# Kernel optimization log

Measured on AMD Instinct MI355X. Metric: run time of the kernel, lower is better.

The kernel has to match this reference:

```python
"""Two-layer hybrid decoder trunk (YOCO-style dual path).

Layer 1 (self-decoder, mixer A): sandwich-RMSNorm around one mixer sub-layer whose
single combined input projection feeds (i) a chunked gated linear attention branch
(GLA, 4 heads, low-rank data-dependent forget gate) and (ii) a 4-head cross-attention
into 256 memory tokens; each branch is multiplied by its own SiLU gate path and the
concatenated branches go through one output projection.
Layer 2 (cross-decoder, mixer B): multi-head latent attention (low-rank q, low-rank
compressed KV latent + decoupled rotary key) whose K/V side is computed ONCE from the
residual stream after the last A layer and shared by every B layer; plus the same
memory cross-attention branch, SiLU gates, one output projection, sandwich norm.

Inputs: x (BATCH, SEQ, D_MODEL) f32, mem (BATCH, 256, D_MODEL) f32,
positions (BATCH, SEQ) int32, plus weights. Output: (BATCH, SEQ, D_MODEL).
"""
import jax, jax.numpy as jnp
from jax import lax
import numpy as np

D_MODEL = 2048
BATCH = 4
SEQ = 4096
DEPTH = 2

N_A_LAYERS = DEPTH // 2
N_B_LAYERS = DEPTH - N_A_LAYERS
N_MEM = 256
MEM_HEADS = 4
MEM_HEAD_DIM = D_MODEL // 16
MEM_WIDTH = MEM_HEADS * MEM_HEAD_DIM
BRANCH_WIDTH = D_MODEL - MEM_WIDTH
GLA_HEADS = 4
GLA_DV = BRANCH_WIDTH // GLA_HEADS
GLA_DK = GLA_DV // 2
GLA_GATE_RANK = 16
GLA_GATE_NORM = 16.0
GLA_CHUNK = 64
MLA_HEADS = 12
MLA_V_DIM = BRANCH_WIDTH // MLA_HEADS
MLA_NOPE_DIM = 128
MLA_ROPE_DIM = 64
MLA_Q_RANK = D_MODEL // 4
MLA_KV_RANK = D_MODEL // 4
ROPE_THETA = 10000.0
Q_BLOCK = 128
EPS = 1e-6

A_SPLITS = [GLA_HEADS * GLA_DK, GLA_HEADS * GLA_DK, BRANCH_WIDTH, GLA_GATE_RANK,
            BRANCH_WIDTH, MEM_WIDTH, MEM_WIDTH]
A_IN_WIDTH = sum(A_SPLITS)
B_SPLITS = [MLA_Q_RANK, BRANCH_WIDTH, MEM_WIDTH, MEM_WIDTH]
B_IN_WIDTH = sum(B_SPLITS)
MLA_QK_DIM = MLA_NOPE_DIM + MLA_ROPE_DIM


def _split(t, sizes):
    return jnp.split(t, list(np.cumsum(sizes)[:-1]), axis=-1)


def rmsnorm(x, g):
    xf = x.astype(jnp.float32)
    xf = xf * lax.rsqrt(jnp.mean(xf * xf, axis=-1, keepdims=True) + EPS)
    return (xf * g.astype(jnp.float32)).astype(x.dtype)


def rope(x, positions):
    r = x.shape[-1]
    freqs = ROPE_THETA ** (-jnp.arange(0, r, 2, dtype=jnp.float32) / r)
    ang = positions.astype(jnp.float32)[..., None] * freqs
    ang = ang.reshape(ang.shape[:2] + (1,) * (x.ndim - 3) + (r // 2,))
    cos, sin = jnp.cos(ang), jnp.sin(ang)
    xf = x.astype(jnp.float32)
    x1, x2 = xf[..., : r // 2], xf[..., r // 2:]
    return jnp.concatenate([x1 * cos - x2 * sin, x2 * cos + x1 * sin], axis=-1).astype(x.dtype)


def mem_attend(q, mem, mem_g, w_kv):
    b_, s_ = q.shape[:2]
    m_ = mem.shape[1]
    k, v = jnp.split(rmsnorm(mem, mem_g) @ w_kv, 2, axis=-1)
    k = k.reshape(b_, m_, MEM_HEADS, MEM_HEAD_DIM)
    v = v.reshape(b_, m_, MEM_HEADS, MEM_HEAD_DIM)
    qh = q.reshape(b_, s_, MEM_HEADS, MEM_HEAD_DIM)
    s = jnp.einsum('bshd,bmhd->bhsm', qh, k).astype(jnp.float32) * MEM_HEAD_DIM ** -0.5
    p = jax.nn.softmax(s, axis=-1).astype(v.dtype)
    return jnp.einsum('bhsm,bmhd->bshd', p, v).reshape(b_, s_, MEM_WIDTH)


def gla_chunked(q, k, v, log_a):
    b_, s_ = q.shape[:2]
    nc = s_ // GLA_CHUNK

    def to_chunks(t):
        return t.astype(jnp.float32).reshape(b_, nc, GLA_CHUNK, GLA_HEADS, t.shape[-1]).transpose(1, 0, 3, 2, 4)

    qc, kc, vc, gc = to_chunks(q), to_chunks(k), to_chunks(v), to_chunks(log_a)
    causal = jnp.tril(jnp.ones((GLA_CHUNK, GLA_CHUNK), dtype=bool))[None, None, :, :, None]

    def step(state, inp):
        qi, ki, vi, gi = inp
        cum = jnp.cumsum(gi, axis=2)
        o_inter = jnp.einsum('bhck,bhkv->bhcv', qi * jnp.exp(cum), state)
        diff = cum[:, :, :, None, :] - cum[:, :, None, :, :]
        decay = jnp.where(causal, jnp.exp(jnp.where(causal, diff, 0.0)), 0.0)
        attn = jnp.einsum('bhtk,bhsk,bhtsk->bhts', qi, ki, decay)
        o_intra = jnp.einsum('bhts,bhsv->bhtv', attn, vi)
        last = cum[:, :, -1:, :]
        state = jnp.exp(last[:, :, 0, :])[..., None] * state + jnp.einsum(
            'bhsk,bhsv->bhkv', ki * jnp.exp(last - cum), vi)
        return state, o_inter + o_intra

    s0 = jnp.zeros((b_, GLA_HEADS, GLA_DK, GLA_DV), jnp.float32)
    _, o = lax.scan(step, s0, (qc, kc, vc, gc))
    return o.transpose(1, 0, 3, 2, 4).reshape(b_, s_, GLA_HEADS, GLA_DV).astype(v.dtype)


def layer_a(x, mem, pre_g, w_in, w_g2, b_g, gla_g, mem_g, w_mem_kv, w_out, post_g):
    b_, s_ = x.shape[:2]
    h = rmsnorm(x, pre_g)
    q, k, v, g_lr, z, mq, mz = _split(h @ w_in, A_SPLITS)
    q = q.reshape(b_, s_, GLA_HEADS, GLA_DK) * GLA_DK ** -0.5
    k = k.reshape(b_, s_, GLA_HEADS, GLA_DK)
    v = v.reshape(b_, s_, GLA_HEADS, GLA_DV)
    log_a = jax.nn.log_sigmoid((g_lr @ w_g2 + b_g).astype(jnp.float32)) / GLA_GATE_NORM
    log_a = log_a.reshape(b_, s_, GLA_HEADS, GLA_DK)
    o = rmsnorm(gla_chunked(q, k, v, log_a), gla_g)
    gla_out = o.reshape(b_, s_, BRANCH_WIDTH) * jax.nn.silu(z)
    mem_out = mem_attend(mq, mem, mem_g, w_mem_kv) * jax.nn.silu(mz)
    y = jnp.concatenate([gla_out, mem_out], axis=-1) @ w_out
    return x + rmsnorm(y, post_g)


def shared_mla_kv(x, positions, kv_in_g, w_dkv, kv_g, w_uk, w_uv):
    b_, s_ = x.shape[:2]
    c, k_rope = _split(rmsnorm(x, kv_in_g) @ w_dkv, [MLA_KV_RANK, MLA_ROPE_DIM])
    c = rmsnorm(c, kv_g)
    k_nope = (c @ w_uk).reshape(b_, s_, MLA_HEADS, MLA_NOPE_DIM)
    v = (c @ w_uv).reshape(b_, s_, MLA_HEADS, MLA_V_DIM)
    k_rope = rope(k_rope, positions)
    return k_nope, k_rope, v


def mla_attention(q_nope, q_rope, k_nope, k_rope, v):
    b_, s_ = q_nope.shape[:2]
    nb = s_ // Q_BLOCK
    qn = q_nope.reshape(b_, nb, Q_BLOCK, MLA_HEADS, MLA_NOPE_DIM).transpose(1, 0, 3, 2, 4)
    qr = q_rope.reshape(b_, nb, Q_BLOCK, MLA_HEADS, MLA_ROPE_DIM).transpose(1, 0, 3, 2, 4)
    kpos = jnp.arange(s_)

    def block(args):
        qn_b, qr_b, start = args
        s = jnp.einsum('bhqd,bkhd->bhqk', qn_b, k_nope) + jnp.einsum('bhqr,bkr->bhqk', qr_b, k_rope)
        s = s.astype(jnp.float32) * MLA_QK_DIM ** -0.5
        qpos = start + jnp.arange(Q_BLOCK)
        s = jnp.where(kpos[None, :] <= qpos[:, None], s, -jnp.inf)
        p = jax.nn.softmax(s, axis=-1).astype(v.dtype)
        return jnp.einsum('bhqk,bkhd->bqhd', p, v)

    starts = jnp.arange(nb, dtype=jnp.int32) * Q_BLOCK
    o = lax.map(block, (qn, qr, starts))
    return o.transpose(1, 0, 2, 3, 4).reshape(b_, s_, MLA_HEADS, MLA_V_DIM)


def layer_b(x, mem, positions, k_nope, k_rope, v, pre_g, w_in, q_g, w_uq, mem_g, w_mem_kv, w_out, post_g):
    b_, s_ = x.shape[:2]
    h = rmsnorm(x, pre_g)
    cq, z, mq, mz = _split(h @ w_in, B_SPLITS)
    q = (rmsnorm(cq, q_g) @ w_uq).reshape(b_, s_, MLA_HEADS, MLA_QK_DIM)
    q_nope, q_rope = q[..., :MLA_NOPE_DIM], rope(q[..., MLA_NOPE_DIM:], positions)
    o = mla_attention(q_nope, q_rope, k_nope, k_rope, v)
    mla_out = o.reshape(b_, s_, BRANCH_WIDTH) * jax.nn.silu(z)
    mem_out = mem_attend(mq, mem, mem_g, w_mem_kv) * jax.nn.silu(mz)
    y = jnp.concatenate([mla_out, mem_out], axis=-1) @ w_out
    return x + rmsnorm(y, post_g)


def setup_inputs(seed: int = 0) -> dict:
    key = jax.random.key(seed)
    ks = jax.random.split(key, 32)
    f32 = jnp.float32

    def w(k, shape, fan_in):
        return jax.random.normal(k, shape, f32) * fan_in ** -0.5

    def gain(k, shape):
        return 1.0 + 0.05 * jax.random.normal(k, shape, f32)

    na, nbl = N_A_LAYERS, N_B_LAYERS
    return {
        'x': jax.random.normal(ks[0], (BATCH, SEQ, D_MODEL), f32),
        'mem': jax.random.normal(ks[1], (BATCH, N_MEM, D_MODEL), f32),
        'positions': (jax.random.randint(ks[2], (BATCH, 1), 0, 512, dtype=jnp.int32)
                      + jnp.arange(SEQ, dtype=jnp.int32)[None, :]),
        'a_pre_norm': gain(ks[3], (na, D_MODEL)),
        'a_w_in': w(ks[4], (na, D_MODEL, A_IN_WIDTH), D_MODEL),
        'a_w_g2': w(ks[5], (na, GLA_GATE_RANK, GLA_HEADS * GLA_DK), GLA_GATE_RANK),
        'a_b_g': 0.5 + 0.1 * jax.random.normal(ks[6], (na, GLA_HEADS * GLA_DK), f32),
        'a_gla_norm': gain(ks[7], (na, GLA_DV)),
        'a_mem_norm': gain(ks[8], (na, D_MODEL)),
        'a_w_mem_kv': w(ks[9], (na, D_MODEL, 2 * MEM_WIDTH), D_MODEL),
        'a_w_out': w(ks[10], (na, D_MODEL, D_MODEL), D_MODEL),
        'a_post_norm': gain(ks[11], (na, D_MODEL)),
        'kv_in_norm': gain(ks[12], (D_MODEL,)),
        'w_dkv': w(ks[13], (D_MODEL, MLA_KV_RANK + MLA_ROPE_DIM), D_MODEL),
        'kv_norm': gain(ks[14], (MLA_KV_RANK,)),
        'w_uk': w(ks[15], (MLA_KV_RANK, MLA_HEADS * MLA_NOPE_DIM), MLA_KV_RANK),
        'w_uv': w(ks[16], (MLA_KV_RANK, MLA_HEADS * MLA_V_DIM), MLA_KV_RANK),
        'b_pre_norm': gain(ks[17], (nbl, D_MODEL)),
        'b_w_in': w(ks[18], (nbl, D_MODEL, B_IN_WIDTH), D_MODEL),
        'b_q_norm': gain(ks[19], (nbl, MLA_Q_RANK)),
        'b_w_uq': w(ks[20], (nbl, MLA_Q_RANK, MLA_HEADS * MLA_QK_DIM), MLA_Q_RANK),
        'b_mem_norm': gain(ks[21], (nbl, D_MODEL)),
        'b_w_mem_kv': w(ks[22], (nbl, D_MODEL, 2 * MEM_WIDTH), D_MODEL),
        'b_w_out': w(ks[23], (nbl, D_MODEL, D_MODEL), D_MODEL),
        'b_post_norm': gain(ks[24], (nbl, D_MODEL)),
    }


def reference(x, mem, positions, a_pre_norm, a_w_in, a_w_g2, a_b_g, a_gla_norm, a_mem_norm,
              a_w_mem_kv, a_w_out, a_post_norm, kv_in_norm, w_dkv, kv_norm, w_uk, w_uv,
              b_pre_norm, b_w_in, b_q_norm, b_w_uq, b_mem_norm, b_w_mem_kv, b_w_out, b_post_norm):
    k_nope = k_rope = v_sh = None
    for i in range(DEPTH):
        if i < N_A_LAYERS:
            x = layer_a(x, mem, a_pre_norm[i], a_w_in[i], a_w_g2[i], a_b_g[i], a_gla_norm[i],
                        a_mem_norm[i], a_w_mem_kv[i], a_w_out[i], a_post_norm[i])
        else:
            j = i - N_A_LAYERS
            if j == 0:
                k_nope, k_rope, v_sh = shared_mla_kv(x, positions, kv_in_norm, w_dkv, kv_norm, w_uk, w_uv)
            x = layer_b(x, mem, positions, k_nope, k_rope, v_sh, b_pre_norm[j], b_w_in[j], b_q_norm[j],
                        b_w_uq[j], b_mem_norm[j], b_w_mem_kv[j], b_w_out[j], b_post_norm[j])
    return x
```

## Files before the change

kernel.hip:

```cpp
#include <hip/hip_runtime.h>
#include <hip/hip_cooperative_groups.h>
#include <cstdio>
namespace cg = cooperative_groups;

#define DI __device__ __forceinline__
#define LAS __attribute__((address_space(3)))
typedef unsigned short bf16_t;
typedef short bf16x8 __attribute__((ext_vector_type(8)));
typedef float f32x4 __attribute__((ext_vector_type(4)));
typedef float f32x2 __attribute__((ext_vector_type(2)));
typedef float f32x16 __attribute__((ext_vector_type(16)));
typedef unsigned u32x4 __attribute__((ext_vector_type(4)));
typedef unsigned u32x2 __attribute__((ext_vector_type(2)));
typedef __bf16 bf16nx2 __attribute__((ext_vector_type(2)));

constexpr int T = 16384, DM = 2048, SEQ = 4096;
constexpr int NTHR = 512;
constexpr int NA = 4352;
constexpr int A_Q = 0, A_K = 768, A_Z = 1536, A_MQ = 3072, A_MZ = 3584, A_G = 4096;
constexpr int NBI = 3840;
constexpr int B_CQ = 0, B_Z = 512, B_MQ = 2048, B_MZ = 2560, B_C = 3072, B_KR = 3584;
constexpr float LOG2E = 1.4426950408889634f;
constexpr float EPS = 1e-6f;

constexpr size_t al256(size_t x) { return (x + 255) & ~(size_t)255; }
constexpr size_t O_CTL = 0;
constexpr size_t CTL_BYTES = 16384;
constexpr size_t O_WA_IN = CTL_BYTES;
constexpr size_t O_WA_V = O_WA_IN + (size_t)NA * 2048 * 2;
constexpr size_t O_WA_OUT = O_WA_V + (size_t)1536 * 2048 * 2;
constexpr size_t O_WMK_A = O_WA_OUT + (size_t)2048 * 2048 * 2;
constexpr size_t O_WMV_A = O_WMK_A + (size_t)512 * 2048 * 2;
constexpr size_t O_WMK_B = O_WMV_A + (size_t)512 * 2048 * 2;
constexpr size_t O_WMV_B = O_WMK_B + (size_t)512 * 2048 * 2;
constexpr size_t O_WB_IN = O_WMV_B + (size_t)512 * 2048 * 2;
constexpr size_t O_WUK = O_WB_IN + (size_t)NBI * 2048 * 2;
constexpr size_t O_WUV = O_WUK + (size_t)1536 * 512 * 2;
constexpr size_t O_WUQ = O_WUV + (size_t)1536 * 512 * 2;
constexpr size_t O_WB_OUT = O_WUQ + (size_t)2304 * 512 * 2;
constexpr size_t O_MEMN = O_WB_OUT + (size_t)2048 * 2048 * 2;
constexpr size_t O_MEMK_A = O_MEMN + (size_t)1024 * 2048 * 2;
constexpr size_t O_MEMVT_A = O_MEMK_A + (size_t)1024 * 512 * 2;
constexpr size_t O_MEMK_B = O_MEMVT_A + (size_t)1024 * 512 * 2;
constexpr size_t O_MEMVT_B = O_MEMK_B + (size_t)1024 * 512 * 2;
constexpr size_t O_COS = O_MEMVT_B + (size_t)1024 * 512 * 2;
constexpr size_t O_SIN = O_COS + (size_t)T * 32 * 4;
constexpr size_t O_DVEC = O_SIN + (size_t)T * 32 * 4;
constexpr size_t O_H = O_DVEC + (size_t)1024 * 192 * 4;
constexpr size_t O_PROJ = O_H + (size_t)T * 2048 * 2;
constexpr size_t O_VT = O_PROJ + (size_t)T * NA * 2;
constexpr size_t O_ST = O_VT + (size_t)1536 * T * 2;
constexpr size_t O_Q = O_ST;
constexpr size_t O_KF = O_ST + (size_t)T * 2304 * 2;
constexpr size_t O_CN = O_ST + (size_t)1024 * 73728 * 2;
constexpr size_t O_CQN = O_CN + (size_t)T * 512 * 2;
constexpr size_t WS_END = O_CQN + (size_t)T * 512 * 2;
static_assert(WS_END <= (size_t)536870912, "workspace");
static_assert((size_t)T * 2304 * 2 * 2 <= (size_t)1024 * 73728 * 2, "Q+K fit");

DI float bf2f(bf16_t b) { return __uint_as_float(((unsigned)b) << 16); }
DI float bflo(unsigned u) { return __uint_as_float(u << 16); }
DI float bfhi(unsigned u) { return __uint_as_float(u & 0xffff0000u); }
DI unsigned pk2(float lo, float hi) { f32x2 v = {lo, hi}; bf16nx2 r = __builtin_convertvector(v, bf16nx2); return __builtin_bit_cast(unsigned, r); }
DI bf16_t f2bf(float x) { return (bf16_t)(pk2(x, 0.f) & 0xffffu); }
DI f32x4 ldnt_f4(const float* p) { return __builtin_nontemporal_load((const f32x4*)p); }
DI u32x2 ldnt_u2(const void* p) { return __builtin_nontemporal_load((const u32x2*)p); }
DI u32x4 ldnt_u4(const void* p) { return __builtin_nontemporal_load((const u32x4*)p); }
DI void stnt_f4(float* p, f32x4 v) { __builtin_nontemporal_store(v, (f32x4*)p); }
DI void stnt_u2(void* p, u32x2 v) { __builtin_nontemporal_store(v, (u32x2*)p); }
DI float wave_sum(float v) {
#pragma unroll
    for (int o = 32; o >= 1; o >>= 1) v += __shfl_xor(v, o, 64);
    return v;
}
DI float silu(float z) { return z / (1.f + __expf(-z)); }
DI int tokperm16(int p) { const int g = (p >> 2) & 3; const int g2 = (g == 1) ? 2 : (g == 2 ? 1 : g); return (p & ~12) | (g2 << 2); }

typedef const __attribute__((address_space(4))) unsigned char* kargp_t;
struct Ctx {
    kargp_t ka; float* out; unsigned char* ws; LAS unsigned char* lds;
    DI const float* in(int i) const { return *(const float* const __attribute__((address_space(4)))*)(ka + 8 * i); }
};

struct ConvJob { const float* src; const float* src2; const float* gain; const float* gain2; bf16_t* dst; int ldsrc, ldsrc2, K, rows, kind; };
DI ConvJob conv_job(const Ctx& c, int j) {
    ConvJob J; J.src2 = nullptr; J.gain2 = nullptr; J.ldsrc2 = 0;
    unsigned char* ws = c.ws;
    switch (j) {
    case 0: J = ConvJob{c.in(4), nullptr, c.in(3), nullptr, (bf16_t*)(ws + O_WA_IN), 5648, 0, 2048, NA, 0}; break;
    case 1: J = ConvJob{c.in(4), nullptr, c.in(3), nullptr, (bf16_t*)(ws + O_WA_V), 5648, 0, 2048, 1536, 1}; break;
    case 2: J = ConvJob{c.in(10), nullptr, nullptr, nullptr, (bf16_t*)(ws + O_WA_OUT), 2048, 0, 2048, 2048, 2}; break;
    case 3: J = ConvJob{c.in(9), nullptr, c.in(8), nullptr, (bf16_t*)(ws + O_WMK_A), 1024, 0, 2048, 512, 2}; break;
    case 4: J = ConvJob{c.in(9) + 512, nullptr, c.in(8), nullptr, (bf16_t*)(ws + O_WMV_A), 1024, 0, 2048, 512, 2}; break;
    case 5: J = ConvJob{c.in(22), nullptr, c.in(21), nullptr, (bf16_t*)(ws + O_WMK_B), 1024, 0, 2048, 512, 2}; break;
    case 6: J = ConvJob{c.in(22) + 512, nullptr, c.in(21), nullptr, (bf16_t*)(ws + O_WMV_B), 1024, 0, 2048, 512, 2}; break;
    case 7: J = ConvJob{c.in(18), c.in(13), c.in(17), c.in(12), (bf16_t*)(ws + O_WB_IN), 3072, 576, 2048, NBI, 3}; break;
    case 8: J = ConvJob{c.in(15), nullptr, c.in(14), nullptr, (bf16_t*)(ws + O_WUK), 1536, 0, 512, 1536, 2}; break;
    case 9: J = ConvJob{c.in(16), nullptr, c.in(14), nullptr, (bf16_t*)(ws + O_WUV), 1536, 0, 512, 1536, 2}; break;
    case 10: J = ConvJob{c.in(20), nullptr, c.in(19), nullptr, (bf16_t*)(ws + O_WUQ), 2304, 0, 512, 2304, 4}; break;
    default: J = ConvJob{c.in(23), nullptr, nullptr, nullptr, (bf16_t*)(ws + O_WB_OUT), 2048, 0, 2048, 2048, 2}; break;
    }
    return J;
}
constexpr int N_CONV_JOBS = 12;
DI int conv_tiles(int j) {
    switch (j) {
    case 0: return (NA / 64) * 16; case 1: return 24 * 16; case 2: return 32 * 16;
    case 3: case 4: case 5: case 6: return 8 * 16;
    case 7: return (NBI / 64) * 16; case 8: case 9: return 24 * 4; case 10: return 36 * 4; default: return 32 * 16;
    }
}
DI void conv_map(int kind, int n, int& col, float& scale, int& which) {
    which = 0; scale = 1.f; col = n;
    if (kind == 0) {
        if (n < 768) { col = n; scale = 0.07216878364870322f; }
        else if (n < 1536) col = n;
        else if (n < 3072) col = 3088 + (n - 1536);
        else if (n < 3584) { col = 4624 + (n - 3072); scale = 0.08838834764831845f * LOG2E; }
        else if (n < 4096) col = 5136 + (n - 3584);
        else if (n < 4112) col = 3072 + (n - 4096);
        else col = -1;
    } else if (kind == 1) { col = 1536 + n; }
    else if (kind == 3) {
        if (n < 3072) { col = n; if (n >= 2048 && n < 2560) scale = 0.08838834764831845f * LOG2E; }
        else if (n < 3648) { col = n - 3072; which = 1; }
        else col = -1;
    } else if (kind == 4) {
        scale = 0.07216878364870322f * LOG2E;
        const int hd = n / 192, off = n % 192;
        if (off < 128) col = n;
        else { const int p = off - 128, g = p >> 3, e = p & 7; col = hd * 192 + 128 + (e < 4 ? 4 * g + e : 32 + 4 * g + (e - 4)); }
    }
}
DI void conv_tile(const Ctx& c, const ConvJob& J, int tile) {
    const int tid = threadIdx.x;
    const int ktiles = J.K / 128;
    const int n0 = (tile / ktiles) * 64, k0 = (tile % ktiles) * 128;
    LAS bf16_t* sm = (LAS bf16_t*)c.lds;
    const int nq = (tid & 15) * 4, kq = tid >> 4;
    int col, which; float scale; conv_map(J.kind, n0 + nq, col, scale, which);
    const float* src = which ? J.src2 : J.src; const int ld = which ? J.ldsrc2 : J.ldsrc; const float* gain = which ? J.gain2 : J.gain;
    f32x4 v[4];
#pragma unroll
    for (int i = 0; i < 4; ++i) { const int k = k0 + kq + 32 * i; v[i] = (col >= 0) ? ldnt_f4(src + (size_t)k * ld + col) : (f32x4){0.f, 0.f, 0.f, 0.f}; }
#pragma unroll
    for (int i = 0; i < 4; ++i) { const int k = k0 + kq + 32 * i; const float g = (gain ? gain[k] : 1.f) * scale;
#pragma unroll
        for (int e = 0; e < 4; ++e) sm[(nq + e) * 136 + kq + 32 * i] = f2bf(v[i][e] * g); }
    __syncthreads();
#pragma unroll
    for (int i = 0; i < 2; ++i) { const int id = tid + 512 * i, row = id >> 4, ck = id & 15;
        const u32x4 w = *(const LAS u32x4*)(sm + row * 136 + ck * 8);
        *(u32x4*)(J.dst + (size_t)(n0 + row) * J.K + k0 + ck * 8) = w; }
    __syncthreads();
}
DI void norm_rows_f32(const float* src, bf16_t* dst, int nrows) {
    const int lane = threadIdx.x & 63, wv = threadIdx.x >> 6;
    for (int r = blockIdx.x * 8 + wv; r < nrows; r += gridDim.x * 8) {
        const float* p = src + (size_t)r * 2048;
        f32x4 a[8]; float ss = 0.f;
#pragma unroll
        for (int i = 0; i < 8; ++i) { a[i] = ldnt_f4(p + 4 * lane + 256 * i); ss += a[i][0] * a[i][0] + a[i][1] * a[i][1] + a[i][2] * a[i][2] + a[i][3] * a[i][3]; }
        ss = wave_sum(ss); const float rr = rsqrtf(ss * (1.f / 2048.f) + EPS);
#pragma unroll
        for (int i = 0; i < 8; ++i) { u32x2 w; w[0] = pk2(a[i][0] * rr, a[i][1] * rr); w[1] = pk2(a[i][2] * rr, a[i][3] * rr);
            *(u32x2*)(dst + (size_t)r * 2048 + 4 * lane + 256 * i) = w; }
    }
}
DI bool conv_deferred(int j) { return j == 2 || j == 8 || j == 9 || j == 10 || j == 11; }
DI void conv_fill(const Ctx& c, int units, int j_lo, int j_hi) {
    const int G = gridDim.x, r = units % G;
    int nidle = (r == 0) ? G : G - r, me = (r == 0) ? (int)blockIdx.x : (int)blockIdx.x - r;
    if (me < 0) return;
    int base = 0;
    for (int j = j_lo; j <= j_hi; ++j) {
        if (!conv_deferred(j)) continue;
        const int nt = conv_tiles(j); const ConvJob J = conv_job(c, j);
        int first = me - (base % nidle); if (first < 0) first += nidle;
        for (int t = first; t < nt; t += nidle) conv_tile(c, J, t);
        base += nt;
    }
}
DI void phase0(const Ctx& c) {
    int base = 0;
    for (int j = 0; j < N_CONV_JOBS; ++j) {
        if (conv_deferred(j)) continue;
        const int nt = conv_tiles(j); const ConvJob J = conv_job(c, j);
        int first = (int)blockIdx.x - (base % (int)gridDim.x); if (first < 0) first += gridDim.x;
        for (int t = first; t < nt; t += gridDim.x) conv_tile(c, J, t);
        base += nt;
    }
    norm_rows_f32(c.in(0), (bf16_t*)(c.ws + O_H), T);
    norm_rows_f32(c.in(1), (bf16_t*)(c.ws + O_MEMN), 1024);
}

namespace pg8 {
constexpr int BM = 256, BK = 64, HALF = 128, HTB = HALF * BK * 2, STAGE_BYTES = 8 * HTB, NXCD = 8, WGM = 8;
DI int lds_byte(int r, int c) { const int st = (r >> 4) * 2 + (c >> 5), rr = r & 15, cc = c & 31, ob = rr * 64 + cc * 2; return st * 1024 + (ob ^ (((ob >> 9) & 1) << 5)); }
DI void stage_rc(int b, int& R, int& C) { const int st = b / 1024, sb = b % 1024, swz = sb ^ (((sb >> 9) & 1) << 5); R = (st >> 1) * 16 + swz / 64; C = (st & 1) * 32 + (swz % 64) / 2; }
DI int perm32(int rho) { const int n = rho >> 4, i = rho & 15; return 8 * (i >> 2) + 4 * n + (i & 3); }
DI int permT(int rho) { const int n = rho >> 4, i = rho & 15, fq = i >> 2, j = i & 3; return 16 * (fq >> 1) + 4 * ((fq & 1) + 2 * n) + j; }

struct Unit { int pm, pn, gid; };
struct GDesc { const bf16_t* A; const bf16_t* Bt; bf16_t* C; int nM, nN, ldc, mode; };

template <int PH> DI int n_gemms();
template <int PH> DI GDesc gdesc(unsigned char* ws, int gid);
template <int PH> struct PhK;

template <> struct PhK<1> { static constexpr int K = 2048; };
template <> DI int n_gemms<1>() { return 6; }
template <> DI GDesc gdesc<1>(unsigned char* ws, int gid) {
    switch (gid) {
    case 0: return GDesc{(const bf16_t*)(ws + O_H), (const bf16_t*)(ws + O_WA_IN), (bf16_t*)(ws + O_PROJ), 64, 17, NA, 0};
    case 1: return GDesc{(const bf16_t*)(ws + O_WA_V), (const bf16_t*)(ws + O_H), (bf16_t*)(ws + O_VT), 6, 64, T, 1 | 32};
    case 2: return GDesc{(const bf16_t*)(ws + O_MEMN), (const bf16_t*)(ws + O_WMK_A), (bf16_t*)(ws + O_MEMK_A), 4, 2, 512, 0};
    case 3: return GDesc{(const bf16_t*)(ws + O_WMV_A), (const bf16_t*)(ws + O_MEMN), (bf16_t*)(ws + O_MEMVT_A), 2, 4, 1024, 1};
    case 4: return GDesc{(const bf16_t*)(ws + O_MEMN), (const bf16_t*)(ws + O_WMK_B), (bf16_t*)(ws + O_MEMK_B), 4, 2, 512, 0};
    default: return GDesc{(const bf16_t*)(ws + O_WMV_B), (const bf16_t*)(ws + O_MEMN), (bf16_t*)(ws + O_MEMVT_B), 2, 4, 1024, 1};
    }
}
template <> struct PhK<3> { static constexpr int K = 2048; };
template <> DI int n_gemms<3>() { return 1; }
template <> DI GDesc gdesc<3>(unsigned char* ws, int) { return GDesc{(const bf16_t*)(ws + O_H), (const bf16_t*)(ws + O_WA_OUT), (bf16_t*)(ws + O_PROJ), 64, 8, 2048, 0}; }
template <> struct PhK<5> { static constexpr int K = 2048; };
template <> DI int n_gemms<5>() { return 1; }
template <> DI GDesc gdesc<5>(unsigned char* ws, int) { return GDesc{(const bf16_t*)(ws + O_H), (const bf16_t*)(ws + O_WB_IN), (bf16_t*)(ws + O_PROJ), 64, 15, NBI, 0}; }
template <> struct PhK<7> { static constexpr int K = 512; };
template <> DI int n_gemms<7>() { return 3; }
template <> DI GDesc gdesc<7>(unsigned char* ws, int gid) {
    switch (gid) {
    case 0: return GDesc{(const bf16_t*)(ws + O_CQN), (const bf16_t*)(ws + O_WUQ), (bf16_t*)(ws + O_Q), 64, 9, 2304, 4};
    case 1: return GDesc{(const bf16_t*)(ws + O_CN), (const bf16_t*)(ws + O_WUK), (bf16_t*)(ws + O_KF), 64, 6, 2304, 2};
    default: return GDesc{(const bf16_t*)(ws + O_WUV), (const bf16_t*)(ws + O_CN), (bf16_t*)(ws + O_VT), 6, 64, T, 1};
    }
}
template <> struct PhK<9> { static constexpr int K = 2048; };
template <> DI int n_gemms<9>() { return 1; }
template <> DI GDesc gdesc<9>(unsigned char* ws, int) { return GDesc{(const bf16_t*)(ws + O_H), (const bf16_t*)(ws + O_WB_OUT), (bf16_t*)(ws + O_ST), 64, 8, 2048, 0}; }

template <int PH> DI bool next_unit(unsigned char* ws, int i, int G, int c, Unit& u, GDesc& g) {
    long L = (long)i * G + c;
    const int ng = n_gemms<PH>();
    bool found = false;
#pragma unroll
    for (int gid = 0; gid < 6; ++gid) {
        if (gid < ng && !found) {
            const GDesc d = gdesc<PH>(ws, gid); const int nwg = d.nM * d.nN;
            if (L < nwg) {
                int wgid = (int)L; const int nM = d.nM, nN = d.nN;
                { const int q = nwg / NXCD, r = nwg % NXCD, xcd = wgid % NXCD, off = wgid / NXCD; wgid = (xcd < r ? xcd * (q + 1) : r * (q + 1) + (xcd - r) * q) + off; }
                const int nig = WGM * nN, grp = wgid / nig, fm = grp * WGM, gsz = (nM - fm) < WGM ? (nM - fm) : WGM;
                u.pm = fm + ((wgid % nig) % gsz); u.pn = (wgid % nig) / gsz; u.gid = gid; g = d; found = true;
            } else L -= nwg;
        }
    }
    return found;
}

DI void epilogue(const f32x4 (&acc)[2][2][4][2], const Unit& u, const GDesc& g, const float* cosT, const float* sinT, int wr, int wc, int fr, int fq) {
    const int row0 = u.pm * BM + wr * 64 + fr;
#pragma unroll
    for (int bj = 0; bj < 2; ++bj) {
        const int c8 = u.pn * BM + bj * HALF + wc * 32 + 8 * fq;
        int dcol = c8; bool rope = false; int fg = 0;
        if (g.mode & 2) dcol = (c8 >> 7) * 192 + (c8 & 127);
        if (g.mode & 4) { const int off = c8 % 192; if (off >= 128) { rope = true; fg = (off - 128) >> 3; } }
#pragma unroll
        for (int ai = 0; ai < 2; ++ai)
#pragma unroll
            for (int m = 0; m < 4; ++m) {
                const int row = row0 + ai * HALF + m * 16;
                f32x4 v0 = acc[ai][bj][m][0], v1 = acc[ai][bj][m][1];
                if (rope) {
                    const f32x4 cs = *(const f32x4*)(cosT + (size_t)row * 32 + 4 * fg), sn = *(const f32x4*)(sinT + (size_t)row * 32 + 4 * fg);
                    const f32x4 a = v0 * cs - v1 * sn, b = v1 * cs + v0 * sn; v0 = a; v1 = b;
                }
                u32x4 w; w[0] = pk2(v0[0], v0[1]); w[1] = pk2(v0[2], v0[3]); w[2] = pk2(v1[0], v1[1]); w[3] = pk2(v1[2], v1[3]);
                if (g.mode & 32) {
                    const int p = c8 & 63;
                    *(u32x4*)(g.C + ((((size_t)(row >> 5) * (T / 64) + (c8 >> 6)) * 4 + (p >> 4)) * 64 + (row & 31) + 32 * ((p >> 3) & 1)) * 8) = w;
                } else *(u32x4*)(g.C + (size_t)row * g.ldc + dcol) = w;
            }
    }
}

template <int PH>
DI void gemm_phase(LAS unsigned char* lds, unsigned char* ws, const float* cosT, const float* sinT) {
    constexpr int K = PhK<PH>::K, nt = K / BK;
    const int G = gridDim.x, cidx = blockIdx.x;
    const int tid = threadIdx.x, wid = __builtin_amdgcn_readfirstlane(tid >> 6), lane = tid & 63, wr = wid >> 2, wc = wid & 3, fr = lane & 15, fq = lane >> 4;
    unsigned voffA[2], voffB1[2], voffB2[2];
#pragma unroll
    for (int i = 0; i < 2; ++i) { int R, C; stage_rc(tid * 16 + i * 8192, R, C);
        const int Rb1 = (R & ~31) + perm32(R & 31), Rb2 = (R & ~31) + permT(R & 31);
        voffA[i] = (unsigned)(R * K + C) * 2u; voffB1[i] = (unsigned)(Rb1 * K + C) * 2u; voffB2[i] = (unsigned)(Rb2 * K + C) * 2u; }
    const size_t kstep = (size_t)(BK * 2);
    const size_t hstep = (size_t)HALF * K * 2;
    const size_t tstep = 2 * hstep;
    const unsigned ldsw = (unsigned)wid * 1024u;
    const int aoff = lds_byte(wr * 64 + fr, fq * 8), boff = lds_byte(wc * 32 + fr, fq * 8);
#define PG8_SA(b, h) (((b) * 2 + (h)) * HTB)
#define PG8_SB(b, h) ((4 + (b) * 2 + (h)) * HTB)
#define PG8_STAGE(bufoff, gbase, v0, v1) do { \
        __builtin_amdgcn_global_load_lds((const unsigned*)((const char*)(gbase) + (v0)), (LAS unsigned*)(lds + (bufoff) + ldsw), 16, 0, 0); \
        __builtin_amdgcn_global_load_lds((const unsigned*)((const char*)(gbase) + (v1)), (LAS unsigned*)(lds + (bufoff) + ldsw + 8192), 16, 0, 0); } while (0)
#define PG8_LDA(dst, b, h) do { _Pragma("unroll") for (int m = 0; m < 4; ++m) _Pragma("unroll") for (int k = 0; k < 2; ++k) dst[m][k] = *(const LAS bf16x8*)(lds + PG8_SA(b, h) + aoff + m * 2048 + k * 1024); } while (0)
#define PG8_LDB(dst, b, h) do { _Pragma("unroll") for (int n = 0; n < 2; ++n) _Pragma("unroll") for (int k = 0; k < 2; ++k) dst[n][k] = *(const LAS bf16x8*)(lds + PG8_SB(b, h) + boff + n * 2048 + k * 1024); } while (0)
#define PG8_MMA(ai, bj, At, Bt) do { __builtin_amdgcn_s_setprio(1); _Pragma("unroll") for (int m = 0; m < 4; ++m) _Pragma("unroll") for (int n = 0; n < 2; ++n) _Pragma("unroll") for (int k = 0; k < 2; ++k) \
        acc[ai][bj][m][n] = __builtin_amdgcn_mfma_f32_16x16x32_bf16(Bt[n][k], At[m][k], acc[ai][bj][m][n], 0, 0, 0); __builtin_amdgcn_s_setprio(0); } while (0)
#define PG8_WAIT_V(n) asm volatile("s_waitcnt vmcnt(" #n ")" ::: "memory")
#define PG8_WAIT_L(n) asm volatile("s_waitcnt lgkmcnt(" #n ")" ::: "memory")
#define PG8_BAR __builtin_amdgcn_s_barrier()
#define PG8_SCHED __builtin_amdgcn_sched_barrier(0)
    Unit cur, nxt; GDesc gc, gn; int ui = 0;
    if (!next_unit<PH>(ws, 0, G, cidx, cur, gc)) return;
    f32x4 acc[2][2][4][2];
#pragma unroll
    for (int a = 0; a < 2; ++a)
#pragma unroll
        for (int b = 0; b < 2; ++b)
#pragma unroll
            for (int m = 0; m < 4; ++m)
#pragma unroll
                for (int n = 0; n < 2; ++n) acc[a][b][m][n] = (f32x4){0.f, 0.f, 0.f, 0.f};
    bf16x8 At[4][2], B0[2][2], B1[2][2];
    const char* cA = (const char*)gc.A + (size_t)cur.pm * tstep; const char* cB = (const char*)gc.Bt + (size_t)cur.pn * tstep;
    unsigned vbc0 = (gc.mode & 1) ? voffB2[0] : voffB1[0], vbc1 = (gc.mode & 1) ? voffB2[1] : voffB1[1];
    const unsigned va0 = voffA[0], va1 = voffA[1];
    PG8_STAGE(PG8_SB(0, 0), cB, vbc0, vbc1); PG8_STAGE(PG8_SA(0, 0), cA, va0, va1); PG8_STAGE(PG8_SB(0, 1), cB + hstep, vbc0, vbc1); PG8_STAGE(PG8_SA(0, 1), cA + hstep, va0, va1);
    if (wr == 1) PG8_BAR;
    PG8_WAIT_V(4); PG8_BAR;
    PG8_STAGE(PG8_SB(1, 0), cB + kstep, vbc0, vbc1); PG8_STAGE(PG8_SA(1, 0), cA + kstep, va0, va1); PG8_STAGE(PG8_SB(1, 1), cB + hstep + kstep, vbc0, vbc1);
    PG8_WAIT_V(6); PG8_BAR;
    for (;;) {
        const bool has_next = next_unit<PH>(ws, ui + 1, G, cidx, nxt, gn);
        const char* nA = has_next ? (const char*)gn.A + (size_t)nxt.pm * tstep : cA; const char* nB = has_next ? (const char*)gn.Bt + (size_t)nxt.pn * tstep : cB;
        const unsigned vbn0 = has_next ? ((gn.mode & 1) ? voffB2[0] : voffB1[0]) : vbc0, vbn1 = has_next ? ((gn.mode & 1) ? voffB2[1] : voffB1[1]) : vbc1;
        for (int t = 0; t < nt; t += 2) {
            const bool last = (t == nt - 2);
            const char* a1 = cA + (size_t)(t + 1) * kstep;
            const char* a2 = last ? nA : cA + (size_t)(t + 2) * kstep; const char* b2 = last ? nB : cB + (size_t)(t + 2) * kstep;
// ... 505 lines not shown
#pragma unroll
        for (int rr = 0; rr < 2; ++rr) { const bf16_t* pr = projB + (size_t)(r0 + rr) * NBI; uc[rr] = *(const u32x4*)(pr + B_C + 8 * lane); uq[rr] = *(const u32x4*)(pr + B_CQ + 8 * lane); }
        const int rme = r0 + (lane >> 5), i = lane & 31;
        const bf16_t* prm = projB + (size_t)rme * NBI;
        const float x1 = bf2f(prm[B_KR + i]), x2 = bf2f(prm[B_KR + 32 + i]);
        const float pz = (float)pos[rme];
#pragma unroll
        for (int rr = 0; rr < 2; ++rr) {
            const int r = r0 + rr;
            float cv[8], qv[8]; float sc = 0.f, sq = 0.f;
#pragma unroll
            for (int e = 0; e < 4; ++e) { cv[2 * e] = bflo(uc[rr][e]); cv[2 * e + 1] = bfhi(uc[rr][e]); qv[2 * e] = bflo(uq[rr][e]); qv[2 * e + 1] = bfhi(uq[rr][e]); }
#pragma unroll
            for (int e = 0; e < 8; ++e) { sc += cv[e] * cv[e]; sq += qv[e] * qv[e]; }
            sc = wave_sum(sc); sq = wave_sum(sq);
            const float rc = rsqrtf(sc * (1.f / 512.f) + EPS), rq = rsqrtf(sq * (1.f / 512.f) + EPS);
            u32x4 oc, oq;
#pragma unroll
            for (int e = 0; e < 4; ++e) { oc[e] = pk2(cv[2 * e] * rc, cv[2 * e + 1] * rc); oq[e] = pk2(qv[2 * e] * rq, qv[2 * e + 1] * rq); }
            *(u32x4*)(cn + (size_t)r * 512 + 8 * lane) = oc; *(u32x4*)(cqn + (size_t)r * 512 + 8 * lane) = oq;
        }
        {
            const float freq = exp2f(-(float)i * (13.287712379549449f / 32.f));
            float sn, cs; sincosf(pz * freq, &sn, &cs);
            cosT[(size_t)rme * 32 + i] = cs; sinT[(size_t)rme * 32 + i] = sn;
            const float o1 = x1 * cs - x2 * sn, o2 = x2 * cs + x1 * sn;
            const float a1 = __shfl_down(o1, 1, 64), a2 = __shfl_down(o1, 2, 64), a3 = __shfl_down(o1, 3, 64);
            const float b1 = __shfl_down(o2, 1, 64), b2 = __shfl_down(o2, 2, 64), b3 = __shfl_down(o2, 3, 64);
            if ((i & 3) == 0) {
                u32x4 w; w[0] = pk2(o1, a1); w[1] = pk2(a2, a3); w[2] = pk2(o2, b1); w[3] = pk2(b2, b3);
#pragma unroll
                for (int hd = 0; hd < 12; ++hd) *(u32x4*)(kf + (size_t)rme * 2304 + hd * 192 + 128 + 2 * i) = w;
            }
        }
    }
}

#define XB_TMO      128
#define XB_XCNT(j)  (256  + 64 * (j))
#define XB_XSUB(j)  (1280 + 64 * (j))
#define XB_XGEN(j)  (2304 + 64 * (j))
#define XB_TOP      3328
#define XB_TOPGEN   3392
#define XCD_BAR_WORDS 3456
#define XB_SPIN_CAP (1u << 18)

__device__ __forceinline__ unsigned xb_ld(unsigned* p)              { return __hip_atomic_load(p, __ATOMIC_RELAXED, __HIP_MEMORY_SCOPE_AGENT); }
__device__ __forceinline__ unsigned xb_add(unsigned* p, unsigned v) { return __hip_atomic_fetch_add(p, v, __ATOMIC_RELAXED, __HIP_MEMORY_SCOPE_AGENT); }
__device__ __forceinline__ unsigned xb_xcc_id() { return (unsigned)__builtin_amdgcn_s_getreg((3 << 11) | 20) & 0xFu; }
#define XB_SPIN(cond, bar) do { unsigned _sp = 0; while (cond) { __builtin_amdgcn_s_sleep(1); \
    if ((++_sp & 255u) == 0u) { if (xb_ld(&(bar)[XB_TMO])) break; if (_sp > XB_SPIN_CAP) { atomicAdd(&(bar)[XB_TMO], 1u); break; } } } } while (0)

struct XcdBarrier {
    unsigned* bar; unsigned x;
    volatile LAS unsigned* st;
};

__device__ __forceinline__ XcdBarrier xcd_barrier_post(unsigned* bar, volatile LAS unsigned* st) {
    XcdBarrier b; b.bar = bar; b.x = xb_xcc_id(); b.st = st;
    if (threadIdx.x == 0) (void)xb_add(&bar[XB_XCNT(b.x)], 1u);
    return b;
}
__device__ __forceinline__ void xcd_barrier_complete(unsigned* bar, unsigned x, unsigned& nloc, unsigned& nx) {
    const unsigned G = gridDim.x * gridDim.y * gridDim.z;
    unsigned sum, cnt, mine, sp = 0u;
    for (;;) {
        sum = 0u; cnt = 0u; mine = 0u;
#pragma unroll
        for (unsigned j = 0; j < 16; ++j) { const unsigned c = xb_ld(&bar[XB_XCNT(j)]); sum += c; cnt += (c > 0u) ? 1u : 0u; mine = (j == x) ? c : mine; }
        if (sum == G) break;
        __builtin_amdgcn_s_sleep(1);
        if ((++sp & 255u) == 0u) { if (xb_ld(&bar[XB_TMO])) break; if (sp > XB_SPIN_CAP) { atomicAdd(&bar[XB_TMO], 1u); break; } }
    }
    nloc = mine > 0u ? mine : 1u; nx = cnt > 0u ? cnt : 1u;
}

__device__ __forceinline__ void xcd_barrier(const XcdBarrier& b) {
    asm volatile("s_waitcnt vmcnt(0)" ::: "memory");
    __syncthreads();
    if (threadIdx.x == 0) {
        unsigned* bar = b.bar;
        __builtin_amdgcn_s_waitcnt(0);
        unsigned nloc = b.st[0], nx = b.st[1];
        if (nloc == 0u) { xcd_barrier_complete(bar, b.x, nloc, nx); b.st[0] = nloc; b.st[1] = nx; }
        const unsigned old = xb_add(&bar[XB_XSUB(b.x)], 1u);
        const unsigned gen = old / nloc;
        if (old + 1u == (gen + 1u) * nloc) {
            __builtin_amdgcn_fence(__ATOMIC_RELEASE, "agent");
            asm volatile("s_waitcnt vmcnt(0)" ::: "memory");
            const unsigned og = xb_add(&bar[XB_TOP], 1u);
            const unsigned tg = og / nx;
            if (og + 1u == (tg + 1u) * nx) xb_add(&bar[XB_TOPGEN], 1u);
            else XB_SPIN(xb_ld(&bar[XB_TOPGEN]) == tg, bar);
            __builtin_amdgcn_fence(__ATOMIC_ACQUIRE, "agent");
            xb_add(&bar[XB_XGEN(b.x)], 1u);
            asm volatile("s_waitcnt vmcnt(0)" ::: "memory");
        } else {
            XB_SPIN(xb_ld(&bar[XB_XGEN(b.x)]) == gen, bar);
            __builtin_amdgcn_fence(__ATOMIC_ACQUIRE, "agent");
            asm volatile("s_waitcnt vmcnt(0)" ::: "memory");
        }
    }
    __syncthreads();
}


constexpr int LDS_CTL = 131072;
constexpr int LDS_BYTES = 131072 + 64;
struct Args { const float* in[25]; float* out; unsigned char* ws; int ph_lo, ph_hi; };

__global__ void __launch_bounds__(NTHR, 2) yoco_fwd(Args a) {
    extern __shared__ __attribute__((aligned(16))) unsigned char lds_raw[];
    cg::grid_group grid = cg::this_grid();
    Ctx c;
    c.ka = (kargp_t)__builtin_amdgcn_kernarg_segment_ptr();
    c.out = a.out; c.ws = a.ws; c.lds = (LAS unsigned char*)lds_raw;
    const int lo = a.ph_lo, hi = a.ph_hi;
    volatile LAS unsigned* xbst = (volatile LAS unsigned*)(c.lds + LDS_CTL);
    if (threadIdx.x < 4) xbst[threadIdx.x] = 0u;
    __syncthreads();
    XcdBarrier xbar = xcd_barrier_post((unsigned*)(c.ws + O_CTL) + 64, xbst);
    const float* cosT = (const float*)(c.ws + O_COS); const float* sinT = (const float*)(c.ws + O_SIN);
#define IN(k) (lo <= (k) && (k) < hi)
#ifndef DBLMASK
#define DBLMASK 0
#endif
#define REPS(k) for (int rep_ = 0; rep_ < (((DBLMASK >> (k)) & 1) ? 2 : 1); ++rep_)
#define SEAM(k) do { if (IN(k) && IN((k) + 1)) xcd_barrier(xbar); } while (0)
    if (hi == 9999) grid.sync();
    if (IN(0)) REPS(0) phase0(c);
    SEAM(0);
    if (IN(1)) { pg8::gemm_phase<1>(c.lds, c.ws, cosT, sinT); conv_fill(c, 1504, 2, 2); }
    SEAM(1);
    if (IN(2)) {
        for (int s = 0; s < 2; ++s) {
            if (((s ^ (int)blockIdx.x) & 1) == 0) { for (int it = blockIdx.x; it < 1024; it += gridDim.x) gla_local_item(c, it); }
            else { for (int it = blockIdx.x; it < 256; it += gridDim.x)
                mem_item(c, it, (const bf16_t*)(c.ws + O_PROJ), NA, A_MQ, A_MZ, (const bf16_t*)(c.ws + O_MEMK_A), (const bf16_t*)(c.ws + O_MEMVT_A), (bf16_t*)(c.ws + O_H)); }
        }
    }
    SEAM(2);
    if (IN(3)) gla_scan(c);
    SEAM(3);
    if (IN(4)) gla_out_phase(c);
    SEAM(4);
    if (IN(5)) REPS(5) pg8::gemm_phase<3>(c.lds, c.ws, cosT, sinT);
    SEAM(5);
    if (IN(6)) REPS(6) post_rows<true>(c.in(0), (const bf16_t*)(c.ws + O_PROJ), c.in(11), c.out, (bf16_t*)(c.ws + O_H));
    SEAM(6);
    if (IN(7)) { pg8::gemm_phase<5>(c.lds, c.ws, cosT, sinT); conv_fill(c, 960, 8, 11); }
    SEAM(7);
    if (IN(8)) REPS(8) phase6(c);
    SEAM(8);
    const int p9_rem = 1344 % (int)gridDim.x, mem_early = (p9_rem == 0) ? 0 : (((int)gridDim.x - p9_rem) < 256 ? ((int)gridDim.x - p9_rem) : 256);
    if (IN(9)) {
        pg8::gemm_phase<7>(c.lds, c.ws, cosT, sinT);
        if (p9_rem != 0 && (int)blockIdx.x >= p9_rem && (int)blockIdx.x - p9_rem < mem_early)
            mem_item(c, (int)blockIdx.x - p9_rem, (const bf16_t*)(c.ws + O_PROJ), NBI, B_MQ, B_MZ, (const bf16_t*)(c.ws + O_MEMK_B), (const bf16_t*)(c.ws + O_MEMVT_B), (bf16_t*)(c.ws + O_H));
    }
    SEAM(9);
    if (IN(10)) REPS(10) {
        unsigned* ctr = (unsigned*)(c.ws + O_CTL) + rep_;
        LAS unsigned* sh = (LAS unsigned*)(c.lds + LDS_CTL + 16);
        const bf16_t* Qb = (const bf16_t*)(c.ws + O_Q); const bf16_t* Kf = (const bf16_t*)(c.ws + O_KF); const bf16_t* VT = (const bf16_t*)(c.ws + O_VT);
        const bf16_t* projB = (const bf16_t*)(c.ws + O_PROJ); bf16_t* mix = (bf16_t*)(c.ws + O_H);
        for (;;) {
            if (threadIdx.x == 0) *sh = atomicAdd(ctr, 1u);
            __syncthreads();
            const unsigned it = (unsigned)__builtin_amdgcn_readfirstlane((int)*sh);
            __syncthreads();
            if (it >= 768u + 256u - (unsigned)mem_early) break;
            if (it < 768u) {
                const int qb = 15 - (int)(it / 48u), bh = (int)(it % 48u), b = bh / 12, hd = bh % 12;
                const size_t row0 = (size_t)b * SEQ + 256 * qb;
                flash_item<192, true>(c.lds, Qb + row0 * 2304 + hd * 192, 2304, Kf + (size_t)b * SEQ * 2304 + hd * 192, 2304,
                                      VT + (size_t)(hd * 128) * T + (size_t)b * SEQ, T, 256 * (qb + 1), 256 * qb,
                                      projB + row0 * NBI + B_Z + hd * 128, NBI, mix + row0 * 2048 + hd * 128, 2048);
            } else {
                mem_item(c, (int)it - 768 + mem_early, projB, NBI, B_MQ, B_MZ, (const bf16_t*)(c.ws + O_MEMK_B), (const bf16_t*)(c.ws + O_MEMVT_B), mix);
            }
        }
    }
    SEAM(10);
    if (IN(11)) REPS(11) pg8::gemm_phase<9>(c.lds, c.ws, cosT, sinT);
    SEAM(11);
    if (IN(12)) post_rows<false>(c.out, (const bf16_t*)(c.ws + O_ST), c.in(24), c.out, nullptr);
#ifndef GEMM_PROBE
#define GEMM_PROBE 0
#endif
    if (GEMM_PROBE && hi == 13) {
        xcd_barrier(xbar);
        if (GEMM_PROBE & 1) pg8::gemm_phase<1>(c.lds, c.ws, cosT, sinT);
        if (GEMM_PROBE & 2) pg8::gemm_phase<3>(c.lds, c.ws, cosT, sinT);
        if (GEMM_PROBE & 4) pg8::gemm_phase<5>(c.lds, c.ws, cosT, sinT);
        if (GEMM_PROBE & 8) pg8::gemm_phase<7>(c.lds, c.ws, cosT, sinT);
        if (GEMM_PROBE & 16) pg8::gemm_phase<9>(c.lds, c.ws, cosT, sinT);
        if (GEMM_PROBE & 32) gla_scan(c);
        if (GEMM_PROBE & 64) for (int i = 0; i < 20; ++i) xcd_barrier(xbar);
    }
#undef IN
#undef SEAM
}

constexpr int N_PHASES = 13;
#ifndef MK_ONE_LAUNCH
#define MK_ONE_LAUNCH 1
#endif

extern "C" void kernel_launch(void* const* d_in, const int* in_sizes, int n_in, void* d_out, int out_size, void* d_ws, size_t ws_size, hipStream_t stream) {
    static int grid = 0;
    if (grid == 0) {
        if (ws_size < WS_END) { fprintf(stderr, "kernel_launch: workspace too small: %zu < %zu\n", ws_size, (size_t)WS_END); grid = -1; return; }
        int dev = 0, cus = 0, per_cu = 0;
        hipGetDevice(&dev);
        hipDeviceGetAttribute(&cus, hipDeviceAttributeMultiprocessorCount, dev);
        if (hipFuncSetAttribute((const void*)yoco_fwd, hipFuncAttributeMaxDynamicSharedMemorySize, LDS_BYTES) != hipSuccess) { fprintf(stderr, "kernel_launch: hipFuncSetAttribute failed\n"); grid = -1; return; }
        if (hipOccupancyMaxActiveBlocksPerMultiprocessor(&per_cu, (const void*)yoco_fwd, NTHR, LDS_BYTES) != hipSuccess || per_cu < 1) { fprintf(stderr, "kernel_launch: occupancy query gave %d\n", per_cu); per_cu = 1; }
        (void)hipGetLastError();
        grid = cus * 1;
        if (grid <= 0) grid = 256;
    }
    if (grid < 0) return;
    if (hipMemsetAsync((char*)d_ws + O_CTL, 0, CTL_BYTES, stream) != hipSuccess) { fprintf(stderr, "kernel_launch: memset failed\n"); return; }
    Args a{};
    for (int i = 0; i < 25; ++i) a.in[i] = (const float*)d_in[i];
    a.out = (float*)d_out; a.ws = (unsigned char*)d_ws;
#if MK_ONE_LAUNCH
    a.ph_lo = 0; a.ph_hi = N_PHASES;
    void* args[] = {&a};
    hipError_t e = hipLaunchCooperativeKernel((const void*)yoco_fwd, dim3(grid), dim3(NTHR), args, LDS_BYTES, stream);
    if (e != hipSuccess) fprintf(stderr, "cooperative launch failed: %s (grid %d)\n", hipGetErrorString(e), grid);
#else
    for (int p = 0; p < N_PHASES; ++p) {
        a.ph_lo = p; a.ph_hi = p + 1;
        hipLaunchKernelGGL(yoco_fwd, dim3(grid), dim3(NTHR), LDS_BYTES, stream, a);
    }
#endif
}
```

Before: 1.661 ms.

## Software-pipeline weight conversion tiles and drop early mem items in phase 9

Weight conversion is split into a load step and a store step, so each block prefetches the next strided tile's global loads into registers while the current tile is written through LDS. Separately, the early memory-attention items that idle blocks ran during the phase-9 GEMM tail are removed, so all 256 mem items now go through the phase-10 atomic work queue, and phase 9 gains REPS. The prefetch adds register pressure in phase 0 and the conv fill, and removing the tail fill may leave blocks idle at the end of phase 9.

```diff
diff --git a/kernel.hip b/kernel.hip
--- a/kernel.hip
+++ b/kernel.hip
@@ -132,27 +132,38 @@
         else { const int p = off - 128, g = p >> 3, e = p & 7; col = hd * 192 + 128 + (e < 4 ? 4 * g + e : 32 + 4 * g + (e - 4)); }
     }
 }
-DI void conv_tile(const Ctx& c, const ConvJob& J, int tile) {
-    const int tid = threadIdx.x;
-    const int ktiles = J.K / 128;
-    const int n0 = (tile / ktiles) * 64, k0 = (tile % ktiles) * 128;
-    LAS bf16_t* sm = (LAS bf16_t*)c.lds;
-    const int nq = (tid & 15) * 4, kq = tid >> 4;
+struct ConvRegs { f32x4 v[4]; float g[4]; };
+DI void conv_load(const ConvJob& J, int tile, ConvRegs& R) {
+    const int tid = threadIdx.x, ktiles = J.K / 128;
+    const int n0 = (tile / ktiles) * 64, k0 = (tile % ktiles) * 128, nq = (tid & 15) * 4, kq = tid >> 4;
     int col, which; float scale; conv_map(J.kind, n0 + nq, col, scale, which);
     const float* src = which ? J.src2 : J.src; const int ld = which ? J.ldsrc2 : J.ldsrc; const float* gain = which ? J.gain2 : J.gain;
-    f32x4 v[4];
-#pragma unroll
-    for (int i = 0; i < 4; ++i) { const int k = k0 + kq + 32 * i; v[i] = (col >= 0) ? ldnt_f4(src + (size_t)k * ld + col) : (f32x4){0.f, 0.f, 0.f, 0.f}; }
-#pragma unroll
-    for (int i = 0; i < 4; ++i) { const int k = k0 + kq + 32 * i; const float g = (gain ? gain[k] : 1.f) * scale;
-#pragma unroll
-        for (int e = 0; e < 4; ++e) sm[(nq + e) * 136 + kq + 32 * i] = f2bf(v[i][e] * g); }
+#pragma unroll
+    for (int i = 0; i < 4; ++i) { const int k = k0 + kq + 32 * i; R.v[i] = (col >= 0) ? ldnt_f4(src + (size_t)k * ld + col) : (f32x4){0.f, 0.f, 0.f, 0.f}; R.g[i] = (gain ? gain[k] : 1.f) * scale; }
+}
+DI void conv_store(const Ctx& c, const ConvJob& J, int tile, const ConvRegs& R) {
+    const int tid = threadIdx.x, ktiles = J.K / 128;
+    const int n0 = (tile / ktiles) * 64, k0 = (tile % ktiles) * 128, nq = (tid & 15) * 4, kq = tid >> 4;
+    LAS bf16_t* sm = (LAS bf16_t*)c.lds;
+#pragma unroll
+    for (int i = 0; i < 4; ++i)
+#pragma unroll
+        for (int e = 0; e < 4; ++e) sm[(nq + e) * 136 + kq + 32 * i] = f2bf(R.v[i][e] * R.g[i]);
     __syncthreads();
 #pragma unroll
     for (int i = 0; i < 2; ++i) { const int id = tid + 512 * i, row = id >> 4, ck = id & 15;
         const u32x4 w = *(const LAS u32x4*)(sm + row * 136 + ck * 8);
         *(u32x4*)(J.dst + (size_t)(n0 + row) * J.K + k0 + ck * 8) = w; }
     __syncthreads();
+}
+DI void conv_tiles_strided(const Ctx& c, const ConvJob& J, int first, int nt, int stride) {
+    if (first >= nt) return;
+    ConvRegs R; conv_load(J, first, R);
+    for (int t = first; t < nt; t += stride) {
+        const ConvRegs Rc = R;
+        if (t + stride < nt) conv_load(J, t + stride, R);
+        conv_store(c, J, t, Rc);
+    }
 }
 DI void norm_rows_f32(const float* src, bf16_t* dst, int nrows) {
     const int lane = threadIdx.x & 63, wv = threadIdx.x >> 6;
@@ -177,7 +188,7 @@
         if (!conv_deferred(j)) continue;
         const int nt = conv_tiles(j); const ConvJob J = conv_job(c, j);
         int first = me - (base % nidle); if (first < 0) first += nidle;
-        for (int t = first; t < nt; t += nidle) conv_tile(c, J, t);
+        conv_tiles_strided(c, J, first, nt, nidle);
         base += nt;
     }
 }
@@ -187,7 +198,7 @@
         if (conv_deferred(j)) continue;
         const int nt = conv_tiles(j); const ConvJob J = conv_job(c, j);
         int first = (int)blockIdx.x - (base % (int)gridDim.x); if (first < 0) first += gridDim.x;
-        for (int t = first; t < nt; t += gridDim.x) conv_tile(c, J, t);
+        conv_tiles_strided(c, J, first, nt, gridDim.x);
         base += nt;
     }
     norm_rows_f32(c.in(0), (bf16_t*)(c.ws + O_H), T);
@@ -999,12 +1010,7 @@
     SEAM(7);
     if (IN(8)) REPS(8) phase6(c);
     SEAM(8);
-    const int p9_rem = 1344 % (int)gridDim.x, mem_early = (p9_rem == 0) ? 0 : (((int)gridDim.x - p9_rem) < 256 ? ((int)gridDim.x - p9_rem) : 256);
-    if (IN(9)) {
-        pg8::gemm_phase<7>(c.lds, c.ws, cosT, sinT);
-        if (p9_rem != 0 && (int)blockIdx.x >= p9_rem && (int)blockIdx.x - p9_rem < mem_early)
-            mem_item(c, (int)blockIdx.x - p9_rem, (const bf16_t*)(c.ws + O_PROJ), NBI, B_MQ, B_MZ, (const bf16_t*)(c.ws + O_MEMK_B), (const bf16_t*)(c.ws + O_MEMVT_B), (bf16_t*)(c.ws + O_H));
-    }
+    if (IN(9)) REPS(9) pg8::gemm_phase<7>(c.lds, c.ws, cosT, sinT);
     SEAM(9);
     if (IN(10)) REPS(10) {
         unsigned* ctr = (unsigned*)(c.ws + O_CTL) + rep_;
@@ -1016,7 +1022,7 @@
             __syncthreads();
             const unsigned it = (unsigned)__builtin_amdgcn_readfirstlane((int)*sh);
             __syncthreads();
-            if (it >= 768u + 256u - (unsigned)mem_early) break;
+            if (it >= 768u + 256u) break;
             if (it < 768u) {
                 const int qb = 15 - (int)(it / 48u), bh = (int)(it % 48u), b = bh / 12, hd = bh % 12;
                 const size_t row0 = (size_t)b * SEQ + 256 * qb;
@@ -1024,7 +1030,7 @@
                                       VT + (size_t)(hd * 128) * T + (size_t)b * SEQ, T, 256 * (qb + 1), 256 * qb,
                                       projB + row0 * NBI + B_Z + hd * 128, NBI, mix + row0 * 2048 + hd * 128, 2048);
             } else {
-                mem_item(c, (int)it - 768 + mem_early, projB, NBI, B_MQ, B_MZ, (const bf16_t*)(c.ws + O_MEMK_B), (const bf16_t*)(c.ws + O_MEMVT_B), mix);
+                mem_item(c, (int)it - 768, projB, NBI, B_MQ, B_MZ, (const bf16_t*)(c.ws + O_MEMK_B), (const bf16_t*)(c.ws + O_MEMVT_B), mix);
             }
         }
     }
```

New measurement: 1.643 ms, median of 2. Within noise of the previous version (-1.1%).
